# Performance work log

Measured on AMD Instinct MI355X. Metric: run time of the kernel, lower is better.

Reference implementation:

```python
"""One inference step of a chunk-causal hybrid streaming encoder layer (DEPTH layers, here 1).

Each layer: adaLN-modulated pre-RMSNorm -> one combined input projection whose columns are
partitioned among (A) differential attention (NoPE, QK-norm, block-causal chunk mask) and
(B) a short gated causal convolution mixer, plus two per-channel sigmoid branch gates;
each branch is projected to D_MODEL, gates merge them, one output projection, adaLN gate,
residual; then adaLN-modulated pre-RMSNorm -> SwiGLU FFN -> adaLN gate -> residual.

Inputs:
  x_prompt (BATCH, SEQ, D_MODEL), x_sample (DEC_BATCH, DEC_SEQ, D_MODEL)
  cache_k (DEPTH, DEC_BATCH, PAST_LEN, N_HEADS, 2, HEAD_DIM)   QK-normed keys k1/k2
  cache_v (DEPTH, DEC_BATCH, PAST_LEN, N_HEADS, V_DIM)
  state_conv (DEPTH, DEC_BATCH, CONV_WIDTH-1, CONV_DIM)         last conv input rows (C * x_in)
  c_prompt (BATCH, D_MODEL), c_sample (DEC_BATCH, D_MODEL)     conditioning vectors
  weights with leading DEPTH axis.
Outputs (tuple):
  y_prompt (BATCH, SEQ, D_MODEL), y_sample (DEC_BATCH, DEC_SEQ, D_MODEL),
  k_prompt (DEPTH, BATCH, SEQ, N_HEADS, 2, HEAD_DIM), v_prompt (DEPTH, BATCH, SEQ, N_HEADS, V_DIM),
  conv_prompt (DEPTH, BATCH, CONV_WIDTH-1, CONV_DIM),
  k_sample (DEPTH, DEC_BATCH, DEC_SEQ, N_HEADS, 2, HEAD_DIM), v_sample (DEPTH, DEC_BATCH, DEC_SEQ, N_HEADS, V_DIM),
  conv_sample (DEPTH, DEC_BATCH, CONV_WIDTH-1, CONV_DIM)
"""
import math
import jax, jax.numpy as jnp
from jax import lax
import numpy as np

D_MODEL = 1024
BATCH = 8
SEQ = 8192
DEPTH = 1
DEC_BATCH = 8
DEC_SEQ = 32
PAST_LEN = 1024

CHUNK = 64
Q_BLOCK = 128
N_HEADS = 8
HEAD_DIM = 64
V_DIM = 2 * HEAD_DIM
ATTN_DIM = N_HEADS * V_DIM
CONV_DIM = D_MODEL
CONV_WIDTH = 3
D_FF = -(-8 * D_MODEL // (3 * 256)) * 256
EPS = 1e-6
IN_SIZES = (N_HEADS * 2 * HEAD_DIM,
            N_HEADS * 2 * HEAD_DIM,
            ATTN_DIM,
            CONV_DIM,
            CONV_DIM,
            CONV_DIM,
            D_MODEL,
            D_MODEL)
IN_COLS = sum(IN_SIZES)
IN_SPLITS = tuple(int(s) for s in np.cumsum(IN_SIZES)[:-1])


def _rms_norm(x, g):
    xf = x.astype(jnp.float32)
    y = xf * lax.rsqrt(jnp.mean(xf * xf, axis=-1, keepdims=True) + EPS)
    return (y * g.astype(jnp.float32)).astype(x.dtype)


def _lambda_init(layer_idx):
    return 0.8 - 0.6 * math.exp(-0.3 * layer_idx)


def _diff_core(q, k, v, mask, lam):
    s = jnp.einsum('bqhmd,bkhmd->bhmqk', q, k,
                   preferred_element_type=jnp.float32) * (HEAD_DIM ** -0.5)
    if mask is not None:
        s = jnp.where(mask, s, -jnp.inf)
    p = jax.nn.softmax(s, axis=-1)
    a = p[:, :, 0] - lam * p[:, :, 1]
    return jnp.einsum('bhqk,bkhd->bqhd', a.astype(v.dtype), v)


def _attend_prompt(q, k, v, lam):
    B, S = q.shape[0], q.shape[1]
    nb = S // Q_BLOCK
    qb = q.reshape(B, nb, Q_BLOCK, N_HEADS, 2, HEAD_DIM).swapaxes(0, 1)
    kpos = jnp.arange(S)

    def one(args):
        i, qi = args
        qpos = i * Q_BLOCK + jnp.arange(Q_BLOCK)
        limit = (qpos // CHUNK + 1) * CHUNK
        mask = kpos[None, :] < limit[:, None]
        return _diff_core(qi, k, v, mask, lam)

    out = lax.map(one, (jnp.arange(nb), qb))
    return out.swapaxes(0, 1).reshape(B, S, N_HEADS, V_DIM)


def _short_conv(u, prev, w):
    T = u.shape[1]
    up = jnp.concatenate([prev, u], axis=1)
    y = up[:, 0:T] * w[0]
    for j in range(1, CONV_WIDTH):
        y = y + up[:, j:j + T] * w[j]
    return y, up[:, -(CONV_WIDTH - 1):]


def _layer(x, c, past_k, past_v, conv_prev, lambda_init,
           w_ada, b_ada, norm1_g, norm2_g, w_in, q_norm_g, k_norm_g,
           lambda_q1, lambda_k1, lambda_q2, lambda_k2, sub_norm_g,
           w_attn_out, conv_w, w_conv_out, w_out, w_gate_up, w_down):
    B, T = x.shape[0], x.shape[1]
    mod = (jax.nn.silu(c) @ w_ada + b_ada).reshape(B, 6, 1, D_MODEL)
    shift1, scale1, gate1, shift2, scale2, gate2 = [mod[:, i] for i in range(6)]

    h = _rms_norm(x, norm1_g) * (1 + scale1) + shift1
    proj = h @ w_in
    q, k, v, xin, gb, gc, ga_br, gb_br = jnp.split(proj, IN_SPLITS, axis=-1)

    q = _rms_norm(q.reshape(B, T, N_HEADS, 2, HEAD_DIM), q_norm_g)
    k = _rms_norm(k.reshape(B, T, N_HEADS, 2, HEAD_DIM), k_norm_g)
    v = v.reshape(B, T, N_HEADS, V_DIM)
    lam = (jnp.exp(jnp.sum(lambda_q1.astype(jnp.float32) * lambda_k1.astype(jnp.float32)))
           - jnp.exp(jnp.sum(lambda_q2.astype(jnp.float32) * lambda_k2.astype(jnp.float32)))
           + lambda_init)
    if past_k is None:
        o = _attend_prompt(q, k, v, lam)
    else:
        k_all = jnp.concatenate([past_k, k], axis=1)
        v_all = jnp.concatenate([past_v, v], axis=1)
        o = _diff_core(q, k_all, v_all, None, lam)
    o = _rms_norm(o, sub_norm_g) * (1.0 - lambda_init)
    y_a = o.reshape(B, T, ATTN_DIM) @ w_attn_out

    u = gc * xin
    cv, conv_tail = _short_conv(u, conv_prev, conv_w)
    y_b = (gb * cv) @ w_conv_out

    m = jax.nn.sigmoid(ga_br) * y_a + jax.nn.sigmoid(gb_br) * y_b
    x = x + gate1 * (m @ w_out)

    h2 = _rms_norm(x, norm2_g) * (1 + scale2) + shift2
    g, up = jnp.split(h2 @ w_gate_up, 2, axis=-1)
    x = x + gate2 * ((jax.nn.silu(g) * up) @ w_down)
    return x, k, v, conv_tail


def setup_inputs(seed: int = 0) -> dict:
    key = jax.random.key(seed)
    ks = jax.random.split(key, 28)
    f32 = jnp.float32

    def nrm(k, shape, scale):
        return jax.random.normal(k, shape, f32) * scale

    return {
        "x_prompt": nrm(ks[0], (BATCH, SEQ, D_MODEL), 1.0),
        "x_sample": nrm(ks[1], (DEC_BATCH, DEC_SEQ, D_MODEL), 1.0),
        "cache_k": nrm(ks[2], (DEPTH, DEC_BATCH, PAST_LEN, N_HEADS, 2, HEAD_DIM), 1.0),
        "cache_v": nrm(ks[3], (DEPTH, DEC_BATCH, PAST_LEN, N_HEADS, V_DIM), 1.0),
        "state_conv": nrm(ks[4], (DEPTH, DEC_BATCH, CONV_WIDTH - 1, CONV_DIM), 1.0),
        "c_prompt": nrm(ks[5], (BATCH, D_MODEL), 1.0),
        "c_sample": nrm(ks[6], (DEC_BATCH, D_MODEL), 1.0),
        "w_ada": nrm(ks[7], (DEPTH, D_MODEL, 6 * D_MODEL), 0.5 * D_MODEL ** -0.5),
        "b_ada": nrm(ks[8], (DEPTH, 6 * D_MODEL), 0.02),
        "norm1_g": 1.0 + nrm(ks[9], (DEPTH, D_MODEL), 0.02),
        "norm2_g": 1.0 + nrm(ks[10], (DEPTH, D_MODEL), 0.02),
        "w_in": nrm(ks[11], (DEPTH, D_MODEL, IN_COLS), D_MODEL ** -0.5),
        "q_norm_g": 1.0 + nrm(ks[12], (DEPTH, HEAD_DIM), 0.02),
        "k_norm_g": 1.0 + nrm(ks[13], (DEPTH, HEAD_DIM), 0.02),
        "lambda_q1": nrm(ks[14], (DEPTH, HEAD_DIM), 0.1),
        "lambda_k1": nrm(ks[15], (DEPTH, HEAD_DIM), 0.1),
        "lambda_q2": nrm(ks[16], (DEPTH, HEAD_DIM), 0.1),
        "lambda_k2": nrm(ks[17], (DEPTH, HEAD_DIM), 0.1),
        "sub_norm_g": 1.0 + nrm(ks[18], (DEPTH, V_DIM), 0.02),
        "w_attn_out": nrm(ks[19], (DEPTH, ATTN_DIM, D_MODEL), ATTN_DIM ** -0.5),
        "conv_w": nrm(ks[20], (DEPTH, CONV_WIDTH, CONV_DIM), CONV_WIDTH ** -0.5),
        "w_conv_out": nrm(ks[21], (DEPTH, CONV_DIM, D_MODEL), CONV_DIM ** -0.5),
        "w_out": nrm(ks[22], (DEPTH, D_MODEL, D_MODEL), D_MODEL ** -0.5),
        "w_gate_up": nrm(ks[23], (DEPTH, D_MODEL, 2 * D_FF), D_MODEL ** -0.5),
        "w_down": nrm(ks[24], (DEPTH, D_FF, D_MODEL), D_FF ** -0.5),
    }


def reference(x_prompt, x_sample, cache_k, cache_v, state_conv, c_prompt, c_sample,
              w_ada, b_ada, norm1_g, norm2_g, w_in, q_norm_g, k_norm_g,
              lambda_q1, lambda_k1, lambda_q2, lambda_k2, sub_norm_g,
              w_attn_out, conv_w, w_conv_out, w_out, w_gate_up, w_down):
    xp, xs = x_prompt, x_sample
    kp_l, vp_l, cp_l, ksl, vsl, csl = [], [], [], [], [], []
    for l in range(DEPTH):
        lam0 = _lambda_init(l)
        wl = (w_ada[l], b_ada[l], norm1_g[l], norm2_g[l], w_in[l], q_norm_g[l], k_norm_g[l],
              lambda_q1[l], lambda_k1[l], lambda_q2[l], lambda_k2[l], sub_norm_g[l],
              w_attn_out[l], conv_w[l], w_conv_out[l], w_out[l], w_gate_up[l], w_down[l])
        zeros_prev = jnp.zeros((xp.shape[0], CONV_WIDTH - 1, CONV_DIM), xp.dtype)
        xp, kp, vp, cp = _layer(xp, c_prompt, None, None, zeros_prev, lam0, *wl)
        xs, ksn, vsn, csn = _layer(xs, c_sample, cache_k[l], cache_v[l], state_conv[l], lam0, *wl)
        kp_l.append(kp); vp_l.append(vp); cp_l.append(cp)
        ksl.append(ksn); vsl.append(vsn); csl.append(csn)
    k_prompt = jnp.stack(kp_l)
    v_prompt = jnp.stack(vp_l)
    conv_prompt = jnp.stack(cp_l)
    k_sample = jnp.stack(ksl)
    v_sample = jnp.stack(vsl)
    conv_sample = jnp.stack(csl)
    return (xp, xs, k_prompt, v_prompt, conv_prompt, k_sample, v_sample, conv_sample)
```

## Files before the change

### kernel.hip

```cpp
#include <hip/hip_runtime.h>
#include <cstdio>
#include <cstdint>
namespace pg8 {
#define PG8_LAS __attribute__((address_space(3)))
typedef unsigned short bf16_t;
typedef short bf16x8 __attribute__((ext_vector_type(8)));
typedef float f32x4 __attribute__((ext_vector_type(4)));
typedef unsigned u32x4 __attribute__((ext_vector_type(4)));
constexpr int BM = 256, BK = 64, HALF = 128, HTB = HALF * BK * 2  , STAGE_BYTES = 8 * HTB, NXCD = 8, WGM = 8;

__host__ __device__ __forceinline__ int lds_byte(int r, int c) { const int st = (r >> 4) * 2 + (c >> 5), rr = r & 15, cc = c & 31, ob = rr * 64 + cc * 2; return st * 1024 + (ob ^ (((ob >> 9) & 1) << 5)); }
__host__ __device__ __forceinline__ void stage_rc(int b, int& R, int& C) { const int st = b / 1024, sb = b % 1024, swz = sb ^ (((sb >> 9) & 1) << 5); R = (st >> 1) * 16 + swz / 64; C = (st & 1) * 32 + (swz % 64) / 2; }
__host__ __device__ __forceinline__ int perm32(int rho) { const int n = rho >> 4, i = rho & 15; return 8 * (i >> 2) + 4 * n + (i & 3); }

struct Unit { int pm, pn, seg; };
struct Gemm { const bf16_t* A; const bf16_t* Bt; int M, N, K; const bf16_t* A2; const bf16_t* Bt2; };

struct StaticOrder {
    int nM, nN, nwg, G, c;
    __host__ __device__ void init(int M, int N, int G_, int c_) { nM = M / BM; nN = N / BM; nwg = nM * nN; G = G_; c = c_; }
    __host__ __device__ bool next(int i, Unit& u) const {
        const long L = (long)i * G + c; if (L >= nwg) return false;
        int wgid = (int)L; { const int q = nwg / NXCD, r = nwg % NXCD, xcd = wgid % NXCD, off = wgid / NXCD; wgid = (xcd < r ? xcd * (q + 1) : r * (q + 1) + (xcd - r) * q) + off; }
        const int nig = WGM * nN, gid = wgid / nig, fm = gid * WGM, gsz = (nM - fm) < WGM ? (nM - fm) : WGM;
// ... 97 lines not shown
        const float* gp = gate + (size_t)(u.pm >> 5) * 6144 + col0;
        f32x4 g[2][2];
#pragma unroll
        for (int bj = 0; bj < 2; ++bj) { g[bj][0] = *(const f32x4*)(gp + bj * HALF); g[bj][1] = *(const f32x4*)(gp + bj * HALF + 4); }
#pragma unroll
        for (int ai = 0; ai < 2; ++ai)
#pragma unroll
            for (int m = 0; m < 4; ++m) { const size_t ro = (size_t)(row0 + ai * HALF + m * 16) * 1024 + col0;
#pragma unroll
                for (int bj = 0; bj < 2; ++bj) { const size_t o = ro + bj * HALF;
                    if constexpr (!FINAL) { const f32x4 b0 = *(const f32x4*)(xin + o), b1 = *(const f32x4*)(xin + o + 4);
                        *(u32x4*)(x1b + o) = pack8(b0 + g[bj][0] * acc[ai][bj][m][0], b1 + g[bj][1] * acc[ai][bj][m][1]); }
                    else { const u32x4 w = *(const u32x4*)(x1b + o);
                        const f32x4 b0 = {bf_lo(w.x), bf_hi(w.x), bf_lo(w.y), bf_hi(w.y)}, b1 = {bf_lo(w.z), bf_hi(w.z), bf_lo(w.w), bf_hi(w.w)};
                        *(f32x4*)(out + o) = b0 + g[bj][0] * acc[ai][bj][m][0]; *(f32x4*)(out + o + 4) = b1 + g[bj][1] * acc[ai][bj][m][1]; } } }
    }
};
struct EpiSwiglu {
    static constexpr bool PERM = true, AFTER_DRAIN = false, PAIRED = false;
    bf16_t* ACT;
    __device__ __forceinline__ void operator()(const f32x4 (&acc)[2][2][4][2], const Unit& u, int wr, int wc, int fr, int fq) const {
        const int row0 = u.pm * BM + wr * 64 + fr, col0 = u.pn * HALF + wc * 32 + 8 * fq;
#pragma unroll
        for (int ai = 0; ai < 2; ++ai)
#pragma unroll
            for (int m = 0; m < 4; ++m) { f32x4 r[2];
#pragma unroll
                for (int n = 0; n < 2; ++n) { const f32x4 g = acc[ai][0][m][n], up = acc[ai][1][m][n];
#pragma unroll
                    for (int i = 0; i < 4; ++i) r[n][i] = g[i] * sigm(g[i]) * up[i]; }
                *(u32x4*)(ACT + (size_t)(row0 + ai * HALF + m * 16) * 2816 + col0) = pack8(r[0], r[1]); }
    }
};
struct PairOrder { StaticOrder base;
    __device__ __forceinline__ bool next(int i, Unit& u) const { if (!base.next(i >> 1, u)) return false; u.seg = i & 1; return true; }
    __device__ __forceinline__ void a_ready(const Unit&) const {}
    __device__ __forceinline__ void done(const Unit&) const {} };
struct EpiGatePair {
    static constexpr bool PERM = true, AFTER_DRAIN = false, PAIRED = true;
    const bf16_t* GA; const bf16_t* GBr; bf16_t* Mx;
    static __device__ __forceinline__ float em(float x) { return __builtin_amdgcn_exp2f(-1.4426950408889634f * x); }
    __device__ __forceinline__ void mid(f32x4 (&acc)[2][2][4][2], const Unit& u, int wr, int wc, int fr, int fq) const {
        const int row0 = u.pm * BM + wr * 64 + fr, col0 = u.pn * BM + wc * 32 + 8 * fq;
#pragma unroll
        for (int ai = 0; ai < 2; ++ai)
#pragma unroll
            for (int m = 0; m < 4; ++m) { const size_t ro = (size_t)(row0 + ai * HALF + m * 16) * 1024 + col0;
#pragma unroll
                for (int bj = 0; bj < 2; ++bj) { const size_t o = ro + bj * HALF; const u32x4 a = *(const u32x4*)(GA + o), b = *(const u32x4*)(GBr + o);
                    const unsigned aw[4] = {a.x, a.y, a.z, a.w}, bw[4] = {b.x, b.y, b.z, b.w};
#pragma unroll
                    for (int j = 0; j < 4; ++j) { const float r0 = (1.0f + em(fmaxf(bf_lo(bw[j]), -30.f))) * __builtin_amdgcn_rcpf(1.0f + em(bf_lo(aw[j]))), r1 = (1.0f + em(fmaxf(bf_hi(bw[j]), -30.f))) * __builtin_amdgcn_rcpf(1.0f + em(bf_hi(aw[j])));
                        acc[ai][bj][m][j >> 1][2 * (j & 1)] *= r0; acc[ai][bj][m][j >> 1][2 * (j & 1) + 1] *= r1; } } }
    }
    __device__ __forceinline__ void operator()(const f32x4 (&acc)[2][2][4][2], const Unit& u, int wr, int wc, int fr, int fq) const {
        const int row0 = u.pm * BM + wr * 64 + fr, col0 = u.pn * BM + wc * 32 + 8 * fq;
#pragma unroll
        for (int ai = 0; ai < 2; ++ai)
#pragma unroll
            for (int m = 0; m < 4; ++m) { const size_t ro = (size_t)(row0 + ai * HALF + m * 16) * 1024 + col0;
#pragma unroll
                for (int bj = 0; bj < 2; ++bj) { const size_t o = ro + bj * HALF; const u32x4 b = *(const u32x4*)(GBr + o);
                    f32x4 s0, s1; s0[0] = sigm(fmaxf(bf_lo(b.x), -30.f)); s0[1] = sigm(fmaxf(bf_hi(b.x), -30.f)); s0[2] = sigm(fmaxf(bf_lo(b.y), -30.f)); s0[3] = sigm(fmaxf(bf_hi(b.y), -30.f));
                    s1[0] = sigm(fmaxf(bf_lo(b.z), -30.f)); s1[1] = sigm(fmaxf(bf_hi(b.z), -30.f)); s1[2] = sigm(fmaxf(bf_lo(b.w), -30.f)); s1[3] = sigm(fmaxf(bf_hi(b.w), -30.f));
                    *(u32x4*)(Mx + o) = pack8(s0 * acc[ai][bj][m][0], s1 * acc[ai][bj][m][1]); } }
    }
// ... 152 lines not shown
  for(int d0=0;d0<4;++d0){
    const bf16x8 b0=*reinterpret_cast<const bf16x8*>(kb+d0*2048);
    const bf16x8 b1=*reinterpret_cast<const bf16x8*>(kb+d0*2048+512);
    if(d0==0){p0=__builtin_amdgcn_mfma_f32_32x32x16_bf16(b0,qr[0],z,0,0,0);p1=__builtin_amdgcn_mfma_f32_32x32x16_bf16(b1,qr[0],z,0,0,0);}
    else{p0=__builtin_amdgcn_mfma_f32_32x32x16_bf16(b0,qr[d0],p0,0,0,0);p1=__builtin_amdgcn_mfma_f32_32x32x16_bf16(b1,qr[d0],p1,0,0,0);}}
}
__device__ __forceinline__ void kload8(bf16x8*kf,lds_cptr kp){
  kf[0]=*(const __attribute__((address_space(3))) bf16x8*)(kp);      kf[1]=*(const __attribute__((address_space(3))) bf16x8*)(kp+512);
  kf[2]=*(const __attribute__((address_space(3))) bf16x8*)(kp+2048); kf[3]=*(const __attribute__((address_space(3))) bf16x8*)(kp+2560);
  kf[4]=*(const __attribute__((address_space(3))) bf16x8*)(kp+4096); kf[5]=*(const __attribute__((address_space(3))) bf16x8*)(kp+4608);
  kf[6]=*(const __attribute__((address_space(3))) bf16x8*)(kp+6144); kf[7]=*(const __attribute__((address_space(3))) bf16x8*)(kp+6656);
}
__device__ __forceinline__ void kload2(bf16x8*kf,lds_cptr kp,int j){ kf[2*j]=*(const __attribute__((address_space(3))) bf16x8*)(kp+j*2048); kf[2*j+1]=*(const __attribute__((address_space(3))) bf16x8*)(kp+j*2048+512); }
__device__ __forceinline__ s16x4 vtr(lds_cptr p){ return __builtin_bit_cast(s16x4,__builtin_amdgcn_ds_read_tr16_b64_v4i16((__attribute__((address_space(3))) v4i16_t*)p)); }
__device__ __forceinline__ void pv4(f32x16*o,int vb,bf16x8 pa0,bf16x8 pa1,bf16x8 pa2,bf16x8 pa3){
  #pragma unroll
  for(int d0=0;d0<4;++d0){s16x4 lo[4],hi[4];
    #pragma unroll
    for(int ks=0;ks<4;++ks){
      asm volatile("ds_read_b64_tr_b16 %0,%1 offset:%c2":"=&v"(lo[ks]):"v"(vb),"i"(d0*4096+ks*1024):"memory");
      asm volatile("ds_read_b64_tr_b16 %0,%1 offset:%c2":"=&v"(hi[ks]):"v"(vb),"i"(d0*4096+ks*1024+512):"memory");}
    asm volatile("s_waitcnt lgkmcnt(0)":::"memory");SBAR();
    #define PK(k) (bf16x8){lo[k][0],lo[k][1],lo[k][2],lo[k][3],hi[k][0],hi[k][1],hi[k][2],hi[k][3]}
    o[d0]=__builtin_amdgcn_mfma_f32_32x32x16_bf16(pa0,PK(0),o[d0],0,0,0);
    o[d0]=__builtin_amdgcn_mfma_f32_32x32x16_bf16(pa1,PK(1),o[d0],0,0,0);
    o[d0]=__builtin_amdgcn_mfma_f32_32x32x16_bf16(pa2,PK(2),o[d0],0,0,0);
    o[d0]=__builtin_amdgcn_mfma_f32_32x32x16_bf16(pa3,PK(3),o[d0],0,0,0);
    #undef PK
  }
}
#ifndef ATTN_STORE16
#define ATTN_STORE16(p,v) (*(u32x4*)(p)=(v))
#endif
template<bool SHIFT,int OP> __device__ __forceinline__ void attn_unit(int b,int qcol,int vcol,int ocol,int qb,float mshift,int mode,float lam,const float*subg,float gmul,float*o2s,float*kout,float*vout,const bf16*Q,const bf16*__restrict__ K,const bf16*__restrict__ V,bf16*O,char*shm){
  int tid_=threadIdx.x; asm volatile("":"+v"(tid_)); const int tid=tid_,lane=tid&63,r32=lane&31,hi=lane>>5; const int wid=__builtin_amdgcn_readfirstlane(tid>>6);
  const long rowbase=(long)b*SEQ; const int q0=qb*QB;
  const bf16*Qw=Q+(rowbase+q0+wid*QBLK)*DM+qcol;
  const bf16*Kh=K+rowbase*DM+qcol,*Vh=V+rowbase*DM+vcol;
  const unsigned lds0=(unsigned)(uintptr_t)shm;
  float*wsf=(float*)(shm+LDS_WS)+wid*64;
  const bf16*ksrc=Kh+(long)lane*DM+wid*8;
  const bf16*vsrc=Vh+(long)(16*(wid&3)+(lane>>2))*DM+(wid>>2)*32+(lane&3)*8;
  const unsigned kdst=lds0+LDS_K+wid*1024, vdst=lds0+LDS_V+wid*1024;
  #define DMA_K(t,slot) glds16(ksrc+(long)(t)*KVBLK*DM,(unsigned)__builtin_amdgcn_readfirstlane(kdst+(slot)))
  #define DMA_V(t,slot) do{ glds16(vsrc+(long)(t)*KVBLK*DM,(unsigned)__builtin_amdgcn_readfirstlane(vdst+2*(slot))); glds16(vsrc+(long)(t)*KVBLK*DM+64,(unsigned)__builtin_amdgcn_readfirstlane(vdst+2*(slot)+8192)); }while(0)
  const int vb0=(int)(lds0+LDS_V)+((lane>>4)&1)*32+(lane&3)*8+(4*hi+((lane&15)>>2))*64;
  const char*Kbase=shm+LDS_K; bf16x8 kf[8];
  const lds_cptr shm3=(lds_cptr)shm; const lds_cptr kp0=shm3+LDS_K+hi*1024+r32*16; const lds_cptr vp0=shm3+LDS_V+((lane>>4)&1)*32+(lane&3)*8+(4*hi+((lane&15)>>2))*64;
  const int NT=(q0+QB)/KVBLK;
  DMA_K(0,0);DMA_V(0,0);DMA_K(1,SLOTB);
  bf16x8 qr[4];
  #pragma unroll
  for(int d0=0;d0<4;++d0)qr[d0]=*reinterpret_cast<const bf16x8*>(&Qw[(long)r32*DM+d0*16+hi*8]);
  float l_reg=0.f;f32x16 o[4];o[0]=f32x16{};o[1]=f32x16{};o[2]=f32x16{};o[3]=f32x16{};
  const int chunkw=wid>>1;
  #define CMASK_BAND(P0,P1,t) do{int jb_=(t)-(NT-4); if(jb_>chunkw){ asm volatile("":::"memory"); _Pragma("unroll") for(int r=0;r<16;++r){P0[r]=-INFINITY;P1[r]=-INFINITY;} } }while(0)
  #define CMASK(P0,P1,t) CMASK_BAND(P0,P1,t)
  #define EX(v) __builtin_amdgcn_exp2f(v)
  #define EXS(v) (SHIFT?EX((v)-mshift):EX(v))
  f32x16 pA0,pA1,pB0,pB1;
  int sl_prev=0,sl_cur=0,sl_next=SLOTB;
  #define ROT() do{sl_prev=sl_cur;sl_cur=sl_next;sl_next=(sl_next==(NSLOT-1)*SLOTB)?0:sl_next+SLOTB;}while(0)
  DMA_K(2,2*SLOTB);
  WAIT_BAR(4);
  qkt0(pA0,pA1,Kbase,qr,r32,hi);CMASK(pA0,pA1,0);
  _Pragma("unroll") for(int r=0;r<16;++r){pA0[r]=EXS(pA0[r]);pA1[r]=EXS(pA1[r]);}
  WAIT_BAR(0);
// ... 91 lines not shown
      #pragma unroll
      for(int j=0;j<4;++j)o2w[(d0*4+j)*64]=(f32x4o){o[d0][4*j],o[d0][4*j+1],o[d0][4*j+2],o[d0][4*j+3]};
  } else {
    #pragma unroll
    for(int d0=0;d0<4;++d0)
      #pragma unroll
      for(int j=0;j<4;++j){ const f32x4o t=o2w[(d0*4+j)*64]; o[d0][4*j]-=lam*t.x; o[d0][4*j+1]-=lam*t.y; o[d0][4*j+2]-=lam*t.z; o[d0][4*j+3]-=lam*t.w; }
    float sg[4];
    #pragma unroll
    for(int d0=0;d0<4;++d0)sg[d0]=subg[32*d0+r32]*gmul;
    #pragma unroll
    for(int r=0;r<16;++r){ float ss=(o[0][r]*o[0][r]+o[1][r]*o[1][r])+(o[2][r]*o[2][r]+o[3][r]*o[3][r]);
      ss+=__shfl_xor(ss,1);ss+=__shfl_xor(ss,2);ss+=__shfl_xor(ss,4);ss+=__shfl_xor(ss,8);ss+=__shfl_xor(ss,16);
      const float rs=__builtin_amdgcn_rsqf(ss*(1.0f/128.0f)+1e-6f);
      #pragma unroll
      for(int d0=0;d0<4;++d0)o[d0][r]*=rs*sg[d0]; }
    bf16*Ow=O+(rowbase+q0+wid*QBLK)*OP+ocol;
    bf16*stg=(bf16*)(shm+LDS_OST)+wid*2048;
    #pragma unroll
    for(int ps=0;ps<2;++ps){
      #pragma unroll
      for(int r=0;r<16;++r){const int orow=crow(r,hi);
        #pragma unroll
        for(int d0=0;d0<2;++d0)stg[orow*64+d0*32+r32]=__float2bfloat16(o[2*ps+d0][r]);}
      asm volatile("s_waitcnt lgkmcnt(0)":::"memory");
      #pragma unroll
      for(int i=0;i<4;++i){const int row=i*8+(lane>>3),ch=lane&7; const u32x4 v=*(const u32x4*)(stg+row*64+ch*8); ATTN_STORE16(Ow+(long)row*OP+ps*64+ch*8,v);}
      asm volatile("s_waitcnt lgkmcnt(0)":::"memory"); } }
  { typedef float f32x4a __attribute__((ext_vector_type(4)));
    #pragma unroll
    for(int i=0;i<4;++i){ const int gI=tid+512*i,row=gI>>3,c8=gI&7; const u32x4 w=*(const u32x4*)(Kh+(long)(q0+row)*DM+c8*8); float*dst=kout+(rowbase+q0+row)*DM+qcol+c8*8;
      *(f32x4a*)dst=(f32x4a){__uint_as_float(w.x<<16),__uint_as_float(w.x&0xffff0000u),__uint_as_float(w.y<<16),__uint_as_float(w.y&0xffff0000u)};
      *(f32x4a*)(dst+4)=(f32x4a){__uint_as_float(w.z<<16),__uint_as_float(w.z&0xffff0000u),__uint_as_float(w.w<<16),__uint_as_float(w.w&0xffff0000u)}; }
    if(mode==1){
      #pragma unroll
      for(int i=0;i<8;++i){ const int gI=tid+512*i,row=gI>>4,c8=gI&15; const u32x4 w=*(const u32x4*)(Vh+(long)(q0+row)*DM+c8*8); float*dst=vout+(rowbase+q0+row)*DM+vcol+c8*8;
        *(f32x4a*)dst=(f32x4a){__uint_as_float(w.x<<16),__uint_as_float(w.x&0xffff0000u),__uint_as_float(w.y<<16),__uint_as_float(w.y&0xffff0000u)};
        *(f32x4a*)(dst+4)=(f32x4a){__uint_as_float(w.z<<16),__uint_as_float(w.z&0xffff0000u),__uint_as_float(w.w<<16),__uint_as_float(w.w&0xffff0000u)}; } } }
  asm volatile("s_waitcnt lgkmcnt(0)\n\ts_barrier":::"memory");
  #undef DMA_K
  #undef DMA_V
  #undef CMASK
  #undef CMASK_BAND
  #undef ROT
}
#undef SBAR
#undef WAIT_BAR
}
#include <hip/hip_cooperative_groups.h>
namespace cg = cooperative_groups;
constexpr int NWAVES = 8;
constexpr int MP = pg8::MP, MS = pg8::MS, MT = pg8::MT, D = 1024, TP = 8192, TS = 32, PAST = 1024, NIN = 8192, FF = 2816, NGU = 2 * FF;
constexpr float LAM0 = 0.2f;
constexpr size_t MiB = 1u << 20;
constexpr size_t ROWB = (size_t)MT * D * 2;
constexpr size_t WS_MOD = 0;
constexpr size_t WS_WIN = 1 * MiB, WS_WAO = 17 * MiB, WS_WCO = 19 * MiB, WS_WOUT = 21 * MiB, WS_WGU = 23 * MiB, WS_WDN = 34 * MiB;
constexpr size_t WS_XN = 40 * MiB;
constexpr size_t WS_O12 = 40 * MiB;
constexpr size_t WS_T = WS_O12;
constexpr size_t WS_Q = WS_O12 + 2 * ROWB, WS_K = WS_Q + ROWB, WS_V = WS_K + ROWB, WS_U = WS_V + ROWB, WS_GB = WS_U + ROWB, WS_END = WS_GB + ROWB;
constexpr size_t WS_ON = WS_Q;
constexpr size_t WS_MX = WS_K;
constexpr size_t WS_X1B = WS_U;
constexpr size_t WS_XN2 = WS_V;
constexpr size_t WS_ACT = 40 * MiB;
// ... 275 lines not shown
#pragma unroll
            for (int r = 0; r < 16; ++r) acc[r] = 0.f;
#pragma unroll 4
            for (int kk = 0; kk < 64; ++kk) { const int k = slice * 64 + kk; const float w = A.w_ada[(size_t)k * 6144 + n0 + col];
#pragma unroll
                for (int r = 0; r < 16; ++r) acc[r] += cs[r * 1024 + k] * w; }
#pragma unroll
            for (int r = 0; r < 16; ++r) part[(slice * 16 + r) * 32 + col] = acc[r];
            __syncthreads();
            { const int r = tid >> 5; float s = A.b_ada[n0 + col];
#pragma unroll
                for (int sl = 0; sl < 16; ++sl) s += part[(sl * 16 + r) * 32 + col];
                mod[r * 6144 + n0 + col] = s; }
            __syncthreads();
        }
        __syncthreads();
        LAS float* scr = (LAS float*)(lds + wave * 16384);
        constexpr int I_IN = 16 * 256, I_SQ = 16 * 32, I_GU = 16 * 176, I_DN = 44 * 32, NITEMS = I_IN + 3 * I_SQ + I_GU + I_DN;
        for (int it = gw; it < NITEMS; it += NGW) {
            int r = it;
            if (r < I_IN) { const int kb = r / 256, nb = r % 256; transpose_item(A.w_in, D, NIN, (bf16*)(ws + WS_WIN), kb, 32 * nb, win_drow(32 * nb), scr, lane); continue; } r -= I_IN;
            if (r < I_SQ) { transpose_item(A.w_ao, D, D, (bf16*)(ws + WS_WAO), r / 32, 32 * (r % 32), 32 * (r % 32), scr, lane); continue; } r -= I_SQ;
            if (r < I_SQ) { transpose_item(A.w_co, D, D, (bf16*)(ws + WS_WCO), r / 32, 32 * (r % 32), 32 * (r % 32), scr, lane); continue; } r -= I_SQ;
            if (r < I_SQ) { transpose_item(A.w_out, D, D, (bf16*)(ws + WS_WOUT), r / 32, 32 * (r % 32), 32 * (r % 32), scr, lane); continue; } r -= I_SQ;
            if (r < I_GU) { const int kb = r / 176, nb = r % 176; transpose_item(A.w_gu, D, NGU, (bf16*)(ws + WS_WGU), kb, 32 * nb, wgu_drow(32 * nb), scr, lane); continue; } r -= I_GU;
            transpose_item(A.w_dn, FF, D, (bf16*)(ws + WS_WDN), r / 32, 32 * (r % 32), 32 * (r % 32), scr, lane);
        }
    }
    }
    if (__builtin_expect(((const Args*)(kargs_t)__builtin_amdgcn_kernarg_segment_ptr())->ws == nullptr, 0)) grid.sync();
    XBAR();
    {
    PHASE_BEGIN();
    for (int m = gw; m < MT; m += NGW) {
        const float* xr = m < MP ? A.x_prompt + (size_t)m * D : A.x_sample + (size_t)(m - MP) * D;
        const float* mr = mod + (size_t)(m < MP ? (m >> 13) : 8 + ((m - MP) >> 5)) * 6144;
        norm_row(xr, A.norm1_g, mr, mr + 1024, (bf16*)(ws + WS_XN) + (size_t)m * D, lane);
    }
    }
    XBAR();
    {
    PHASE_BEGIN();
    {
        pg8::Gemm g{(const pg8::bf16_t*)(ws + WS_XN), (const pg8::bf16_t*)(ws + WS_WIN), MT, NIN, D}; pg8::StaticOrder S; S.init(MT, NIN, G, bx);
        pg8::EpiInProj E{(pg8::bf16_t*)(ws + WS_Q), (pg8::bf16_t*)(ws + WS_K), (pg8::bf16_t*)(ws + WS_V), (pg8::bf16_t*)(ws + WS_U), (pg8::bf16_t*)(ws + WS_GB),
                         (pg8::bf16_t*)(A.out), (pg8::bf16_t*)(A.out) + (size_t)MT * D, A.out, A.q_norm_g, A.k_norm_g};
        pg8::gemm_phase<pg8::EpiInProj, pg8::StaticOrder, true, true>(lds, g, S, E);
    }
    }
    XBAR();
    {
    PHASE_BEGIN();
    {
        const attn2::bf16* Qp = (const attn2::bf16*)(ws + WS_Q); const attn2::bf16* Kp = (const attn2::bf16*)(ws + WS_K); const attn2::bf16* Vp = (const attn2::bf16*)(ws + WS_V);
        attn2::bf16* Op = (attn2::bf16*)(ws + WS_ON);
        float* o2s = (float*)(ws + WS_O12) + (size_t)vcu * 32768;
        const float mq = wave_max(fabsf(A.q_norm_g[lane])), mk = wave_max(fabsf(A.k_norm_g[lane]));
        const float mshift = __uint_as_float(__builtin_amdgcn_readfirstlane(__float_as_uint(fmaxf(0.f, 64.f * pg8::QK_C2 * mq * mk * 1.02f - 64.f))));
        const float lam = __uint_as_float(__builtin_amdgcn_readfirstlane(__float_as_uint(__expf(wave_sum(A.lq1[lane] * A.lk1[lane])) - __expf(wave_sum(A.lq2[lane] * A.lk2[lane])) + LAM0)));
        const float* subg = A.sub_g;
        float* const kout = A.out + pg8::O_KP; float* const vout = A.out + pg8::O_VP;
#define ATTN_RUN(SH) do { \
        if (G == 256) { const int b = vcu >> 5, lc = vcu & 31, g2 = lc >> 4, s = lc & 15; \
            for (int u = 0; u < 16; ++u) { const int h = 2 * (u >> 2) + g2, mm = 1 - (u & 1), qb = (u & 2) ? 31 - s : s; \
                attn2::attn_unit<SH, 1024>(b, (h * 2 + mm) * 64, h * 128, h * 128, qb, mshift, mm == 0, lam, subg, 1.0f - LAM0, o2s, kout, vout, Qp, Kp, Vp, Op, (char*)lds_raw); } \
        } else { \
            for (int it = vcu; it < 8 * 8 * 32; it += G) { const int b = it >> 8, h = (it >> 5) & 7, qb = it & 31; \
                for (int mm = 1; mm >= 0; --mm) \
                    attn2::attn_unit<SH, 1024>(b, (h * 2 + mm) * 64, h * 128, h * 128, qb, mshift, mm == 0, lam, subg, 1.0f - LAM0, o2s, kout, vout, Qp, Kp, Vp, Op, (char*)lds_raw); } \
        } } while (0)
        if (mshift == 0.f) ATTN_RUN(false); else ATTN_RUN(true);
#undef ATTN_RUN
        asm volatile("s_waitcnt vmcnt(0) lgkmcnt(0)" ::: "memory"); __syncthreads();
        for (int it = (G - 1 - vcu); it < 128; it += G) sample_attn_item(A, lds, it >> 4, (it >> 1) & 7, it & 1, tid);
    }
    }
    XBAR();
    {
    PHASE_BEGIN();
    {
        float lam;
        { const float p1 = lane < 64 ? A.lq1[lane] * A.lk1[lane] : 0.f, p2 = A.lq2[lane] * A.lk2[lane]; lam = __expf(wave_sum(p1)) - __expf(wave_sum(p2)) + LAM0; }
        const bf16* O12 = (const bf16*)(ws + WS_O12); bf16* ON = (bf16*)(ws + WS_ON); const bf16* U = (const bf16*)(ws + WS_U); bf16* GBp = (bf16*)(ws + WS_GB);
        const int c16 = 16 * lane;
        float sg[16], w0[16], w1[16], w2[16];
#pragma unroll
        for (int i = 0; i < 16; ++i) { sg[i] = A.sub_g[(c16 + i) & 127] * (1.0f - LAM0); w0[i] = A.conv_w[c16 + i]; w1[i] = A.conv_w[1024 + c16 + i]; w2[i] = A.conv_w[2048 + c16 + i]; }
        for (int m = gw; m < MT; m += NGW) {
            if (m >= MP) { const v4u* p1 = (const v4u*)(O12 + (size_t)m * 2048 + c16); const v4u* p2 = (const v4u*)(O12 + (size_t)m * 2048 + 1024 + c16);
              float o[16]; float ss = 0.f;
#pragma unroll
              for (int e = 0; e < 2; ++e) { const v4u a = p1[e], c = p2[e];
                  o[8 * e + 0] = bflo(a.x) - lam * bflo(c.x); o[8 * e + 1] = bfhi(a.x) - lam * bfhi(c.x); o[8 * e + 2] = bflo(a.y) - lam * bflo(c.y); o[8 * e + 3] = bfhi(a.y) - lam * bfhi(c.y);
                  o[8 * e + 4] = bflo(a.z) - lam * bflo(c.z); o[8 * e + 5] = bfhi(a.z) - lam * bfhi(c.z); o[8 * e + 6] = bflo(a.w) - lam * bflo(c.w); o[8 * e + 7] = bfhi(a.w) - lam * bfhi(c.w); }
#pragma unroll
              for (int i = 0; i < 16; ++i) ss += o[i] * o[i];
              ss += __shfl_xor(ss, 1); ss += __shfl_xor(ss, 2); ss += __shfl_xor(ss, 4);
              const float rstd = __builtin_amdgcn_rsqf(ss * (1.0f / 128.0f) + pg8::RMS_EPS);
              v4u w[2];
#pragma unroll
              for (int e = 0; e < 2; ++e) { w[e].x = pk2(o[8 * e + 0] * rstd * sg[8 * e + 0], o[8 * e + 1] * rstd * sg[8 * e + 1]); w[e].y = pk2(o[8 * e + 2] * rstd * sg[8 * e + 2], o[8 * e + 3] * rstd * sg[8 * e + 3]);
                  w[e].z = pk2(o[8 * e + 4] * rstd * sg[8 * e + 4], o[8 * e + 5] * rstd * sg[8 * e + 5]); w[e].w = pk2(o[8 * e + 6] * rstd * sg[8 * e + 6], o[8 * e + 7] * rstd * sg[8 * e + 7]); }
              v4u* po = (v4u*)(ON + (size_t)m * D + c16); po[0] = w[0]; po[1] = w[1]; }
            { const bool smp = m >= MP; const int t = smp ? ((m - MP) & 31) : (m & 8191); const int sb = (m - MP) >> 5;
              float u0[16], u1[16], u2[16], gbv[16];
              ld16(U + (size_t)m * D + c16, u0); ld16(GBp + (size_t)m * D + c16, gbv);
              if (t >= 1) ld16(U + (size_t)(m - 1) * D + c16, u1);
              else if (smp) ldf(A.state_conv + (size_t)(sb * 2 + 1) * 1024 + c16, u1);
              else {
#pragma unroll
                  for (int i = 0; i < 16; ++i) u1[i] = 0.f; }
              if (t >= 2) ld16(U + (size_t)(m - 2) * D + c16, u2);
              else if (smp) ldf(A.state_conv + (size_t)(sb * 2 + t) * 1024 + c16, u2);
              else {
#pragma unroll
                  for (int i = 0; i < 16; ++i) u2[i] = 0.f; }
              v4u w[2]; float z[16];
#pragma unroll
              for (int i = 0; i < 16; ++i) z[i] = gbv[i] * (w0[i] * u2[i] + w1[i] * u1[i] + w2[i] * u0[i]);
#pragma unroll
              for (int e = 0; e < 2; ++e) { w[e].x = pk2(z[8 * e + 0], z[8 * e + 1]); w[e].y = pk2(z[8 * e + 2], z[8 * e + 3]); w[e].z = pk2(z[8 * e + 4], z[8 * e + 5]); w[e].w = pk2(z[8 * e + 6], z[8 * e + 7]); }
              v4u* po = (v4u*)(GBp + (size_t)m * D + c16); po[0] = w[0]; po[1] = w[1]; }
        }
    }
    }
    XBAR();
    {
    PHASE_BEGIN();
    {
        { pg8::PairOrder S; S.base.init(MP, D, G, bx);
          pg8::Gemm g{(const pg8::bf16_t*)(ws + WS_ON), (const pg8::bf16_t*)(ws + WS_WAO), MP, D, D, (const pg8::bf16_t*)(ws + WS_GB), (const pg8::bf16_t*)(ws + WS_WCO)};
          pg8::EpiGatePair E{(const pg8::bf16_t*)(A.out), (const pg8::bf16_t*)(A.out) + (size_t)MT * D, (pg8::bf16_t*)(ws + WS_MX)};
          pg8::gemm_phase<pg8::EpiGatePair, pg8::PairOrder, true, true>(lds, g, S, E); }
        small_gemm((const bf16*)(ws + WS_ON) + (size_t)MP * D, (const bf16*)(ws + WS_WAO), D, vcu, G, lds, tid, SmallGate0{(const bf16*)(A.out), (float*)(ws + WS_T)});
        small_gemm((const bf16*)(ws + WS_GB) + (size_t)MP * D, (const bf16*)(ws + WS_WCO), D, vcu, G, lds, tid, SmallGate1{(const bf16*)(A.out) + (size_t)MT * D, (const float*)(ws + WS_T), (bf16*)(ws + WS_MX)});
    }
    }
    XBAR();
    {
    PHASE_BEGIN();
    {
        pg8::Gemm g{(const pg8::bf16_t*)(ws + WS_MX), (const pg8::bf16_t*)(ws + WS_WOUT), MP, D, D}; pg8::StaticOrder S; S.init(MP, D, G, bx);
        pg8::EpiRes<false> E{A.x_prompt, (pg8::bf16_t*)(ws + WS_X1B), nullptr, mod + 2 * 1024};
        pg8::gemm_phase<pg8::EpiRes<false>, pg8::StaticOrder, true, true>(lds, g, S, E);
        small_gemm((const bf16*)(ws + WS_MX) + (size_t)MP * D, (const bf16*)(ws + WS_WOUT), D, vcu, G, lds, tid, SmallRes<false>{A.x_sample - (size_t)MP * D, (bf16*)(ws + WS_X1B), nullptr, mod + 2 * 1024});
    }
    }
    XBAR();
    {
    PHASE_BEGIN();
    for (int m = gw; m < MT; m += NGW) {
        const float* mr = mod + (size_t)(m < MP ? (m >> 13) : 8 + ((m - MP) >> 5)) * 6144;
        norm_row_bf(((const bf16*)(ws + WS_X1B)) + (size_t)m * D, A.norm2_g, mr + 3 * 1024, mr + 4 * 1024, (bf16*)(ws + WS_XN2) + (size_t)m * D, lane);
    }
    }
    XBAR();
    {
    PHASE_BEGIN();
    {
        pg8::Gemm g{(const pg8::bf16_t*)(ws + WS_XN2), (const pg8::bf16_t*)(ws + WS_WGU), MT, NGU, D}; pg8::StaticOrder S; S.init(MT, NGU, G, bx);
        pg8::EpiSwiglu E{(pg8::bf16_t*)(ws + WS_ACT)};
        pg8::gemm_phase<pg8::EpiSwiglu, pg8::StaticOrder, true, true>(lds, g, S, E);
    }
    }
    XBAR();
    {
    PHASE_BEGIN();
    {
        pg8::Gemm g{(const pg8::bf16_t*)(ws + WS_ACT), (const pg8::bf16_t*)(ws + WS_WDN), MP, D, FF}; pg8::StaticOrder S; S.init(MP, D, G, bx);
        pg8::EpiRes<true> E{nullptr, (pg8::bf16_t*)(ws + WS_X1B), A.out, mod + 5 * 1024};
        pg8::gemm_phase<pg8::EpiRes<true>, pg8::StaticOrder, true, true>(lds, g, S, E);
        small_gemm((const bf16*)(ws + WS_ACT) + (size_t)MP * FF, (const bf16*)(ws + WS_WDN), FF, vcu, G, lds, tid, SmallRes<true>{nullptr, (bf16*)(ws + WS_X1B), A.out, mod + 5 * 1024});
    }
    }
}

extern "C" void kernel_launch(void* const* d_in, const int* in_sizes, int n_in, void* d_out, int out_size, void* d_ws, size_t ws_size, hipStream_t stream) {
    static int grid = 0;
    if (grid == 0) {
        if (n_in != 25 || (size_t)out_size != pg8::O_END || ws_size < WS_END) { fprintf(stderr, "kernel_launch: unexpected shapes: n_in %d out %d ws %zu\n", n_in, out_size, ws_size); grid = -1; return; }
        int dev = 0, cus = 0, per_cu = 0;
        hipGetDevice(&dev); hipDeviceGetAttribute(&cus, hipDeviceAttributeMultiprocessorCount, dev);
        if (hipFuncSetAttribute((const void*)fwd_megakernel, hipFuncAttributeMaxDynamicSharedMemorySize, LDS_BYTES) != hipSuccess) { fprintf(stderr, "kernel_launch: hipFuncSetAttribute failed\n"); grid = -1; return; }
        if (hipOccupancyMaxActiveBlocksPerMultiprocessor(&per_cu, (const void*)fwd_megakernel, NWAVES * 64, LDS_BYTES) != hipSuccess || per_cu < 1) { fprintf(stderr, "kernel_launch: occupancy query gave %d\n", per_cu); per_cu = 1; }
        (void)hipGetLastError();
        grid = cus * 1;
    }
    if (grid < 0) return;
    Args a{};
    const float** f = (const float**)&a;
    for (int i = 0; i < 25; ++i) f[i] = (const float*)d_in[i];
    a.out = (float*)d_out; a.ws = (unsigned char*)d_ws;
    if (hipMemsetAsync((char*)d_ws + WS_BAR, 0, 16384, stream) != hipSuccess) { fprintf(stderr, "kernel_launch: hipMemsetAsync failed\n"); return; }
// ... 5 lines not shown
```

Measured before the change: 4.716 ms.

## Overlap sample-row GEMM tiles with norm phases and fuse prompt conv into attention

In the norm1 and norm2 phases, a subset of workgroups normalizes the small decoder-sample rows and then immediately computes that sample tile of the following GEMM, while the remaining workgroups normalize the prompt rows. The subsequent GEMM phases then cover only the prompt rows. Separately, the prompt-side causal conv plus gate is folded into the attention unit epilogue, so the later elementwise phase handles only sample rows. This aims to fill idle time inside barrier-separated phases and remove a full pass over the prompt conv data, but it adds more work and code to the attention units and introduces load imbalance risk.

```diff
diff --git a/kernel.hip b/kernel.hip
--- a/kernel.hip
+++ b/kernel.hip
@@ -153,6 +153,10 @@
                 *(u32x4*)(ACT + (size_t)(row0 + ai * HALF + m * 16) * 2816 + col0) = pack8(r[0], r[1]); }
     }
 };
+struct SingleOrder { int pm, pn;
+    __device__ __forceinline__ bool next(int i, Unit& u) const { if (i != 0) return false; u.pm = pm; u.pn = pn; u.seg = 0; return true; }
+    __device__ __forceinline__ void a_ready(const Unit&) const {}
+    __device__ __forceinline__ void done(const Unit&) const {} };
 struct PairOrder { StaticOrder base;
     __device__ __forceinline__ bool next(int i, Unit& u) const { if (!base.next(i >> 1, u)) return false; u.seg = i & 1; return true; }
     __device__ __forceinline__ void a_ready(const Unit&) const {}
@@ -371,7 +375,7 @@
 #ifndef ATTN_STORE16
 #define ATTN_STORE16(p,v) (*(u32x4*)(p)=(v))
 #endif
-template<bool SHIFT,int OP> __device__ __forceinline__ void attn_unit(int b,int qcol,int vcol,int ocol,int qb,float mshift,int mode,float lam,const float*subg,float gmul,float*o2s,float*kout,float*vout,const bf16*Q,const bf16*__restrict__ K,const bf16*__restrict__ V,bf16*O,char*shm){
+template<bool SHIFT,int OP> __device__ __forceinline__ void attn_unit(int b,int qcol,int vcol,int ocol,int qb,float mshift,int mode,float lam,const float*subg,float gmul,float*o2s,float*kout,float*vout,const bf16*Uc,bf16*GBc,const float*convw,const bf16*Q,const bf16*__restrict__ K,const bf16*__restrict__ V,bf16*O,char*shm){
   int tid_=threadIdx.x; asm volatile("":"+v"(tid_)); const int tid=tid_,lane=tid&63,r32=lane&31,hi=lane>>5; const int wid=__builtin_amdgcn_readfirstlane(tid>>6);
   const long rowbase=(long)b*SEQ; const int q0=qb*QB;
   const bf16*Qw=Q+(rowbase+q0+wid*QBLK)*DM+qcol;
@@ -529,6 +533,20 @@
     for(int i=0;i<4;++i){ const int gI=tid+512*i,row=gI>>3,c8=gI&7; const u32x4 w=*(const u32x4*)(Kh+(long)(q0+row)*DM+c8*8); float*dst=kout+(rowbase+q0+row)*DM+qcol+c8*8;
       *(f32x4a*)dst=(f32x4a){__uint_as_float(w.x<<16),__uint_as_float(w.x&0xffff0000u),__uint_as_float(w.y<<16),__uint_as_float(w.y&0xffff0000u)};
       *(f32x4a*)(dst+4)=(f32x4a){__uint_as_float(w.z<<16),__uint_as_float(w.z&0xffff0000u),__uint_as_float(w.w<<16),__uint_as_float(w.w&0xffff0000u)}; }
+    { const int c8=tid&7; float cw0[8],cw1[8],cw2[8];
+      #pragma unroll
+      for(int e=0;e<8;++e){ cw0[e]=convw[qcol+c8*8+e]; cw1[e]=convw[1024+qcol+c8*8+e]; cw2[e]=convw[2048+qcol+c8*8+e]; }
+      #pragma unroll
+      for(int i=0;i<4;++i){ const int row=(tid+512*i)>>3, tt=q0+row; const long mrow=rowbase+tt; const u32x4 zz={0u,0u,0u,0u};
+        const u32x4 a0=*(const u32x4*)(Uc+mrow*DM+qcol+c8*8), gw_=*(const u32x4*)(GBc+mrow*DM+qcol+c8*8);
+        const u32x4 a1=tt>=1?*(const u32x4*)(Uc+(mrow-1)*DM+qcol+c8*8):zz, a2=tt>=2?*(const u32x4*)(Uc+(mrow-2)*DM+qcol+c8*8):zz;
+        const unsigned w0_[4]={a0.x,a0.y,a0.z,a0.w},w1_[4]={a1.x,a1.y,a1.z,a1.w},w2_[4]={a2.x,a2.y,a2.z,a2.w},wg_[4]={gw_.x,gw_.y,gw_.z,gw_.w}; unsigned zo[4];
+        #pragma unroll
+        for(int j=0;j<4;++j){
+          const float zl=__uint_as_float(wg_[j]<<16)*(cw0[2*j]*__uint_as_float(w2_[j]<<16)+cw1[2*j]*__uint_as_float(w1_[j]<<16)+cw2[2*j]*__uint_as_float(w0_[j]<<16));
+          const float zh=__uint_as_float(wg_[j]&0xffff0000u)*(cw0[2*j+1]*__uint_as_float(w2_[j]&0xffff0000u)+cw1[2*j+1]*__uint_as_float(w1_[j]&0xffff0000u)+cw2[2*j+1]*__uint_as_float(w0_[j]&0xffff0000u));
+          zo[j]=cvtpk_s(zl,zh); }
+        *(u32x4*)(GBc+mrow*DM+qcol+c8*8)=(u32x4){zo[0],zo[1],zo[2],zo[3]}; } }
     if(mode==1){
       #pragma unroll
       for(int i=0;i<8;++i){ const int gI=tid+512*i,row=gI>>4,c8=gI&15; const u32x4 w=*(const u32x4*)(Vh+(long)(q0+row)*DM+c8*8); float*dst=vout+(rowbase+q0+row)*DM+vcol+c8*8;
@@ -870,17 +888,29 @@
     XBAR();
     {
     PHASE_BEGIN();
-    for (int m = gw; m < MT; m += NGW) {
-        const float* xr = m < MP ? A.x_prompt + (size_t)m * D : A.x_sample + (size_t)(m - MP) * D;
-        const float* mr = mod + (size_t)(m < MP ? (m >> 13) : 8 + ((m - MP) >> 5)) * 6144;
-        norm_row(xr, A.norm1_g, mr, mr + 1024, (bf16*)(ws + WS_XN) + (size_t)m * D, lane);
+    constexpr int NS1 = NIN / 256;
+    if (G > 2 * NS1 && vcu < NS1) {
+        for (int m = MP + wave; m < MT; m += NWAVES) { const float* mr = mod + (size_t)(8 + ((m - MP) >> 5)) * 6144;
+            norm_row(A.x_sample + (size_t)(m - MP) * D, A.norm1_g, mr, mr + 1024, (bf16*)(ws + WS_XN) + (size_t)m * D, lane); }
+        asm volatile("s_waitcnt vmcnt(0)" ::: "memory"); __syncthreads();
+        pg8::Gemm g{(const pg8::bf16_t*)(ws + WS_XN), (const pg8::bf16_t*)(ws + WS_WIN), MT, NIN, D}; pg8::SingleOrder S{MP / 256, vcu};
+        pg8::EpiInProj E{(pg8::bf16_t*)(ws + WS_Q), (pg8::bf16_t*)(ws + WS_K), (pg8::bf16_t*)(ws + WS_V), (pg8::bf16_t*)(ws + WS_U), (pg8::bf16_t*)(ws + WS_GB),
+                         (pg8::bf16_t*)(A.out), (pg8::bf16_t*)(A.out) + (size_t)MT * D, A.out, A.q_norm_g, A.k_norm_g};
+        pg8::gemm_phase<pg8::EpiInProj, pg8::SingleOrder, true, true>(lds, g, S, E);
+    } else {
+        const bool split = G > 2 * NS1; const int w0 = split ? (vcu - NS1) * NWAVES + wave : gw, nw = split ? (G - NS1) * NWAVES : NGW, mend = split ? MP : MT;
+        for (int m = w0; m < mend; m += nw) {
+            const float* xr = m < MP ? A.x_prompt + (size_t)m * D : A.x_sample + (size_t)(m - MP) * D;
+            const float* mr = mod + (size_t)(m < MP ? (m >> 13) : 8 + ((m - MP) >> 5)) * 6144;
+            norm_row(xr, A.norm1_g, mr, mr + 1024, (bf16*)(ws + WS_XN) + (size_t)m * D, lane);
+        }
     }
     }
     XBAR();
     {
     PHASE_BEGIN();
     {
-        pg8::Gemm g{(const pg8::bf16_t*)(ws + WS_XN), (const pg8::bf16_t*)(ws + WS_WIN), MT, NIN, D}; pg8::StaticOrder S; S.init(MT, NIN, G, bx);
+        pg8::Gemm g{(const pg8::bf16_t*)(ws + WS_XN), (const pg8::bf16_t*)(ws + WS_WIN), MT, NIN, D}; pg8::StaticOrder S; S.init(G > 2 * (NIN / 256) ? MP : MT, NIN, G, bx);
         pg8::EpiInProj E{(pg8::bf16_t*)(ws + WS_Q), (pg8::bf16_t*)(ws + WS_K), (pg8::bf16_t*)(ws + WS_V), (pg8::bf16_t*)(ws + WS_U), (pg8::bf16_t*)(ws + WS_GB),
                          (pg8::bf16_t*)(A.out), (pg8::bf16_t*)(A.out) + (size_t)MT * D, A.out, A.q_norm_g, A.k_norm_g};
         pg8::gemm_phase<pg8::EpiInProj, pg8::StaticOrder, true, true>(lds, g, S, E);
@@ -898,14 +928,15 @@
         const float lam = __uint_as_float(__builtin_amdgcn_readfirstlane(__float_as_uint(__expf(wave_sum(A.lq1[lane] * A.lk1[lane])) - __expf(wave_sum(A.lq2[lane] * A.lk2[lane])) + LAM0)));
         const float* subg = A.sub_g;
         float* const kout = A.out + pg8::O_KP; float* const vout = A.out + pg8::O_VP;
+        const attn2::bf16* Ucp = (const attn2::bf16*)(ws + WS_U); attn2::bf16* GBcp = (attn2::bf16*)(ws + WS_GB);
 #define ATTN_RUN(SH) do { \
         if (G == 256) { const int b = vcu >> 5, lc = vcu & 31, g2 = lc >> 4, s = lc & 15; \
             for (int u = 0; u < 16; ++u) { const int h = 2 * (u >> 2) + g2, mm = 1 - (u & 1), qb = (u & 2) ? 31 - s : s; \
-                attn2::attn_unit<SH, 1024>(b, (h * 2 + mm) * 64, h * 128, h * 128, qb, mshift, mm == 0, lam, subg, 1.0f - LAM0, o2s, kout, vout, Qp, Kp, Vp, Op, (char*)lds_raw); } \
+                attn2::attn_unit<SH, 1024>(b, (h * 2 + mm) * 64, h * 128, h * 128, qb, mshift, mm == 0, lam, subg, 1.0f - LAM0, o2s, kout, vout, Ucp, GBcp, A.conv_w, Qp, Kp, Vp, Op, (char*)lds_raw); } \
         } else { \
             for (int it = vcu; it < 8 * 8 * 32; it += G) { const int b = it >> 8, h = (it >> 5) & 7, qb = it & 31; \
                 for (int mm = 1; mm >= 0; --mm) \
-                    attn2::attn_unit<SH, 1024>(b, (h * 2 + mm) * 64, h * 128, h * 128, qb, mshift, mm == 0, lam, subg, 1.0f - LAM0, o2s, kout, vout, Qp, Kp, Vp, Op, (char*)lds_raw); } \
+                    attn2::attn_unit<SH, 1024>(b, (h * 2 + mm) * 64, h * 128, h * 128, qb, mshift, mm == 0, lam, subg, 1.0f - LAM0, o2s, kout, vout, Ucp, GBcp, A.conv_w, Qp, Kp, Vp, Op, (char*)lds_raw); } \
         } } while (0)
         if (mshift == 0.f) ATTN_RUN(false); else ATTN_RUN(true);
 #undef ATTN_RUN
@@ -924,7 +955,7 @@
         float sg[16], w0[16], w1[16], w2[16];
 #pragma unroll
         for (int i = 0; i < 16; ++i) { sg[i] = A.sub_g[(c16 + i) & 127] * (1.0f - LAM0); w0[i] = A.conv_w[c16 + i]; w1[i] = A.conv_w[1024 + c16 + i]; w2[i] = A.conv_w[2048 + c16 + i]; }
-        for (int m = gw; m < MT; m += NGW) {
+        for (int m = MP + gw; m < MT; m += NGW) {
             if (m >= MP) { const v4u* p1 = (const v4u*)(O12 + (size_t)m * 2048 + c16); const v4u* p2 = (const v4u*)(O12 + (size_t)m * 2048 + 1024 + c16);
               float o[16]; float ss = 0.f;
 #pragma unroll
@@ -987,16 +1018,27 @@
     XBAR();
     {
     PHASE_BEGIN();
-    for (int m = gw; m < MT; m += NGW) {
-        const float* mr = mod + (size_t)(m < MP ? (m >> 13) : 8 + ((m - MP) >> 5)) * 6144;
-        norm_row_bf(((const bf16*)(ws + WS_X1B)) + (size_t)m * D, A.norm2_g, mr + 3 * 1024, mr + 4 * 1024, (bf16*)(ws + WS_XN2) + (size_t)m * D, lane);
+    constexpr int NS5 = NGU / 256;
+    if (G > 2 * NS5 && vcu < NS5) {
+        for (int m = MP + wave; m < MT; m += NWAVES) { const float* mr = mod + (size_t)(8 + ((m - MP) >> 5)) * 6144;
+            norm_row_bf(((const bf16*)(ws + WS_X1B)) + (size_t)m * D, A.norm2_g, mr + 3 * 1024, mr + 4 * 1024, (bf16*)(ws + WS_XN2) + (size_t)m * D, lane); }
+        asm volatile("s_waitcnt vmcnt(0)" ::: "memory"); __syncthreads();
+        pg8::Gemm g{(const pg8::bf16_t*)(ws + WS_XN2), (const pg8::bf16_t*)(ws + WS_WGU), MT, NGU, D}; pg8::SingleOrder S{MP / 256, vcu};
+        pg8::EpiSwiglu E{(pg8::bf16_t*)(ws + WS_ACT)};
+        pg8::gemm_phase<pg8::EpiSwiglu, pg8::SingleOrder, true, true>(lds, g, S, E);
+    } else {
+        const bool split = G > 2 * NS5; const int w0 = split ? (vcu - NS5) * NWAVES + wave : gw, nw = split ? (G - NS5) * NWAVES : NGW, mend = split ? MP : MT;
+        for (int m = w0; m < mend; m += nw) {
+            const float* mr = mod + (size_t)(m < MP ? (m >> 13) : 8 + ((m - MP) >> 5)) * 6144;
+            norm_row_bf(((const bf16*)(ws + WS_X1B)) + (size_t)m * D, A.norm2_g, mr + 3 * 1024, mr + 4 * 1024, (bf16*)(ws + WS_XN2) + (size_t)m * D, lane);
+        }
     }
     }
     XBAR();
     {
     PHASE_BEGIN();
     {
-        pg8::Gemm g{(const pg8::bf16_t*)(ws + WS_XN2), (const pg8::bf16_t*)(ws + WS_WGU), MT, NGU, D}; pg8::StaticOrder S; S.init(MT, NGU, G, bx);
+        pg8::Gemm g{(const pg8::bf16_t*)(ws + WS_XN2), (const pg8::bf16_t*)(ws + WS_WGU), MT, NGU, D}; pg8::StaticOrder S; S.init(G > 2 * (NGU / 256) ? MP : MT, NGU, G, bx);
         pg8::EpiSwiglu E{(pg8::bf16_t*)(ws + WS_ACT)};
         pg8::gemm_phase<pg8::EpiSwiglu, pg8::StaticOrder, true, true>(lds, g, S, E);
     }
```

Measured after the change: 4.670 ms. Within noise of the previous version (-1.0%).
